# Kernel optimization log

Hardware: AMD Instinct MI355X
Metric: run time of the kernel (lower is better)

The kernel has to match this reference:

```python
"""Hybrid autoregressive decoder trunk: 4 post-norm (DeepNorm) layers.

Each layer: macaron half-step SwiGLU FFN -> token mixing -> macaron half-step SwiGLU FFN,
with x <- LayerNorm(alpha * x + sublayer(x)) around every sub-layer.
Even layers: one combined input projection feeding two parallel head groups,
  (A) DSA-style sparse attention (lightweight indexer, top-k key selection, gathered keys) and
  (B) differential attention (two softmax maps per head, learned lambda);
  head outputs are concatenated into one output projection.
Odd layers: Conformer convolution module (pointwise+GLU, causal depthwise conv width 31,
  LayerNorm over channels, swish, pointwise).
A T5-style learned relative-position bias (32 log-spaced buckets per head, one table shared
by all layers) is added to the softmax logits of mixers A and B.

Input  x: (BATCH, SEQ, D_MODEL) float32
Output  : (BATCH, SEQ, D_MODEL)
"""
import math
import jax, jax.numpy as jnp
from jax import lax
import numpy as np

D_MODEL = 1024
BATCH = 2
SEQ = 8192
DEPTH = 4

HA = 8
DA = 64
HI = 8
DI = 64
TOPK_MAX = 256
HB = 4
DB = 64
CONV_W = 31
D_FF = 2816
NUM_BUCKETS = 32
MAX_DISTANCE = 128
QBLK = 128
ALPHA = (2 * DEPTH) ** 0.25
BETA = (8 * DEPTH) ** -0.25
LN_EPS = 1e-5
SPLITS = (HA * DA, HA * DA, HA * DA, HI * DI, DI, HI, HB * 2 * DB, HB * 2 * DB, HB * 2 * DB)
P_MIX = sum(SPLITS)


def layer_norm(x, g, b):
    xf = x.astype(jnp.float32)
    mu = jnp.mean(xf, axis=-1, keepdims=True)
    var = jnp.mean(jnp.square(xf - mu), axis=-1, keepdims=True)
    y = (xf - mu) * lax.rsqrt(var + LN_EPS)
    return (y * g.astype(jnp.float32) + b.astype(jnp.float32)).astype(x.dtype)


def rms_norm(x, g):
    xf = x.astype(jnp.float32)
    y = xf * lax.rsqrt(jnp.mean(jnp.square(xf), axis=-1, keepdims=True) + LN_EPS)
    return (y * g.astype(jnp.float32)).astype(x.dtype)


def swiglu_ffn(x, w_in, w_out):
    a, u = jnp.split(x @ w_in, 2, axis=-1)
    return (jax.nn.silu(a) * u) @ w_out


def t5_bucket(n):
    n = jnp.maximum(n, 0)
    max_exact = NUM_BUCKETS // 2
    nf = jnp.maximum(n, 1).astype(jnp.float32)
    large = max_exact + (jnp.log(nf / max_exact) / math.log(MAX_DISTANCE / max_exact)
                         * (NUM_BUCKETS - max_exact)).astype(jnp.int32)
    large = jnp.minimum(large, NUM_BUCKETS - 1)
    return jnp.where(n < max_exact, n, large)


def dsa_attention(q, k, v, iq, ik, iw, rel_bias):
    B, S = q.shape[0], q.shape[1]
    top_k = min(TOPK_MAX, S // 4)
    n_blocks = S // QBLK
    key_pos = jnp.arange(S)

    def block(i):
        t0 = i * QBLK
        qb = lax.dynamic_slice_in_dim(q, t0, QBLK, axis=1)
        iqb = lax.dynamic_slice_in_dim(iq, t0, QBLK, axis=1)
        iwb = lax.dynamic_slice_in_dim(iw, t0, QBLK, axis=1)
        qpos = t0 + jnp.arange(QBLK)
        causal = key_pos[None, :] <= qpos[:, None]
        idx_logits = jnp.einsum('bqhd,bsd->bqhs', iqb, ik) * (DI ** -0.5)
        score = jnp.einsum('bqh,bqhs->bqs', iwb, jax.nn.relu(idx_logits))
        score = jnp.where(causal[None], score.astype(jnp.float32), -jnp.inf)
        _, sel = lax.top_k(score, top_k)
        valid = sel <= qpos[None, :, None]
        k_sel = jax.vmap(lambda kk, ss: kk[ss])(k, sel)
        v_sel = jax.vmap(lambda vv, ss: vv[ss])(v, sel)
        logits = jnp.einsum('bqhd,bqkhd->bhqk', qb, k_sel).astype(jnp.float32) * (DA ** -0.5)
        bias = rel_bias[t5_bucket(qpos[None, :, None] - sel)]
        logits = logits + jnp.transpose(bias, (0, 3, 1, 2)).astype(jnp.float32)
        logits = jnp.where(valid[:, None], logits, -jnp.inf)
        p = jax.nn.softmax(logits, axis=-1).astype(v.dtype)
        return jnp.einsum('bhqk,bqkhd->bqhd', p, v_sel)

    out = lax.map(block, jnp.arange(n_blocks))
    return jnp.transpose(out, (1, 0, 2, 3, 4)).reshape(B, S, HA, DA)


def diff_attention(q, k, v, lam_full, rel_bias):
    B, S = q.shape[0], q.shape[1]
    n_blocks = S // QBLK
    key_pos = jnp.arange(S)

    def block(i):
        t0 = i * QBLK
        qb = lax.dynamic_slice_in_dim(q, t0, QBLK, axis=1)
        qpos = t0 + jnp.arange(QBLK)
        causal = key_pos[None, :] <= qpos[:, None]
        logits = jnp.einsum('bqhmd,bshmd->bhmqs', qb, k).astype(jnp.float32) * (DB ** -0.5)
        bias = rel_bias[t5_bucket(qpos[:, None] - key_pos[None, :])]
        logits = logits + jnp.transpose(bias, (2, 0, 1))[None, :, None].astype(jnp.float32)
        logits = jnp.where(causal[None, None, None], logits, -jnp.inf)
        p = jax.nn.softmax(logits, axis=-1)
        attn = (p[:, :, 0] - lam_full * p[:, :, 1]).astype(v.dtype)
        return jnp.einsum('bhqs,bshe->bqhe', attn, v)

    out = lax.map(block, jnp.arange(n_blocks))
    return jnp.transpose(out, (1, 0, 2, 3, 4)).reshape(B, S, HB, 2 * DB)


def attention_mixer(x, w_in, ik_g, ik_b, lam, subln_g, w_out, rel_bias, layer_idx):
    B, S, _ = x.shape
    h = x @ w_in
    qa, ka, va, iq, ik, iw, qb, kb, vb = jnp.split(h, np.cumsum(SPLITS)[:-1].tolist(), axis=-1)
    ik = layer_norm(ik, ik_g, ik_b)
    iw = iw * (HI ** -0.5)
    o_a = dsa_attention(qa.reshape(B, S, HA, DA), ka.reshape(B, S, HA, DA), va.reshape(B, S, HA, DA),
                        iq.reshape(B, S, HI, DI), ik, iw, rel_bias[:, :HA])
    lam_init = 0.8 - 0.6 * math.exp(-0.3 * layer_idx)
    lamf = lam.astype(jnp.float32)
    lam_full = jnp.exp(jnp.sum(lamf[0] * lamf[1])) - jnp.exp(jnp.sum(lamf[2] * lamf[3])) + lam_init
    o_b = diff_attention(qb.reshape(B, S, HB, 2, DB), kb.reshape(B, S, HB, 2, DB),
                         vb.reshape(B, S, HB, 2 * DB), lam_full, rel_bias[:, HA:])
    o_b = rms_norm(o_b, subln_g) * (1.0 - lam_init)
    o = jnp.concatenate([o_a.reshape(B, S, HA * DA), o_b.reshape(B, S, HB * 2 * DB)], axis=-1)
    return o @ w_out


def conv_module(x, w_in, dw, dw_b, g, b, w_out):
    h = x @ w_in
    a, gate = jnp.split(h, 2, axis=-1)
    h = a * jax.nn.sigmoid(gate)
    h = lax.conv_general_dilated(h, dw[:, None, :].astype(h.dtype), window_strides=(1,),
                                 padding=[(CONV_W - 1, 0)],
                                 dimension_numbers=('NWC', 'WIO', 'NWC'),
                                 feature_group_count=D_MODEL) + dw_b
    h = jax.nn.silu(layer_norm(h, g, b))
    return h @ w_out


def setup_inputs(seed: int = 0) -> dict:
    key = jax.random.key(seed)
    ks = jax.random.split(key, 24)
    n_even = (DEPTH + 1) // 2
    n_odd = DEPTH // 2
    D = D_MODEL
    f32 = jnp.float32
    nrm = lambda k, shape, s: (jax.random.normal(k, shape, f32) * s)
    return {
        "x": nrm(ks[0], (BATCH, SEQ, D), 1.0),
        "ffn_in": nrm(ks[1], (DEPTH, 2, D, 2 * D_FF), D ** -0.5),
        "ffn_out": nrm(ks[2], (DEPTH, 2, D_FF, D), BETA * D_FF ** -0.5),
        "ln_g": 1.0 + nrm(ks[3], (DEPTH, 3, D), 0.02),
        "ln_b": nrm(ks[4], (DEPTH, 3, D), 0.02),
        "rel_bias": nrm(ks[5], (NUM_BUCKETS, HA + HB), 0.5),
        "mix_w_in": nrm(ks[6], (n_even, D, P_MIX), D ** -0.5),
        "idx_k_g": 1.0 + nrm(ks[7], (n_even, DI), 0.02),
        "idx_k_b": nrm(ks[8], (n_even, DI), 0.02),
        "diff_lambda": nrm(ks[9], (n_even, 4, DB), 0.1),
        "diff_subln_g": 1.0 + nrm(ks[10], (n_even, 2 * DB), 0.02),
        "mix_w_out": nrm(ks[11], (n_even, D, D), BETA * D ** -0.5),
        "conv_w_in": nrm(ks[12], (n_odd, D, 2 * D), D ** -0.5),
        "conv_dw": nrm(ks[13], (n_odd, CONV_W, D), CONV_W ** -0.5),
        "conv_dw_b": nrm(ks[14], (n_odd, D), 0.02),
        "conv_ln_g": 1.0 + nrm(ks[15], (n_odd, D), 0.02),
        "conv_ln_b": nrm(ks[16], (n_odd, D), 0.02),
        "conv_w_out": nrm(ks[17], (n_odd, D, D), BETA * D ** -0.5),
    }


def reference(x, ffn_in, ffn_out, ln_g, ln_b, rel_bias, mix_w_in, idx_k_g, idx_k_b,
              diff_lambda, diff_subln_g, mix_w_out, conv_w_in, conv_dw, conv_dw_b,
              conv_ln_g, conv_ln_b, conv_w_out):
    for l in range(DEPTH):
        j = l // 2
        x = layer_norm(ALPHA * x + 0.5 * swiglu_ffn(x, ffn_in[l, 0], ffn_out[l, 0]), ln_g[l, 0], ln_b[l, 0])
        if l % 2 == 0:
            m = attention_mixer(x, mix_w_in[j], idx_k_g[j], idx_k_b[j], diff_lambda[j],
                                diff_subln_g[j], mix_w_out[j], rel_bias, l)
        else:
            m = conv_module(x, conv_w_in[j], conv_dw[j], conv_dw_b[j], conv_ln_g[j],
                            conv_ln_b[j], conv_w_out[j])
        x = layer_norm(ALPHA * x + m, ln_g[l, 1], ln_b[l, 1])
        x = layer_norm(ALPHA * x + 0.5 * swiglu_ffn(x, ffn_in[l, 1], ffn_out[l, 1]), ln_g[l, 2], ln_b[l, 2])
    return x
```

## Files before the change

### kernel.hip

```cpp
#include <hip/hip_runtime.h>
#include <hip/hip_cooperative_groups.h>
#include <cstdio>
#include <cstdint>
#include <cmath>
namespace cg = cooperative_groups;
namespace pg8 {
#define PG8_LAS __attribute__((address_space(3)))
typedef unsigned short bf16_t;
typedef short bf16x8 __attribute__((ext_vector_type(8)));
typedef float f32x4 __attribute__((ext_vector_type(4)));
typedef unsigned u32x4 __attribute__((ext_vector_type(4)));
constexpr int BM = 256, BK = 64, HALF = 128, HTB = HALF * BK * 2  , STAGE_BYTES = 8 * HTB, NXCD = 8, WGM = 8;

__host__ __device__ __forceinline__ int lds_byte(int r, int c) { const int st = (r >> 4) * 2 + (c >> 5), rr = r & 15, cc = c & 31, ob = rr * 64 + cc * 2; return st * 1024 + (ob ^ (((ob >> 9) & 1) << 5)); }
__host__ __device__ __forceinline__ void stage_rc(int b, int& R, int& C) { const int st = b / 1024, sb = b % 1024, swz = sb ^ (((sb >> 9) & 1) << 5); R = (st >> 1) * 16 + swz / 64; C = (st & 1) * 32 + (swz % 64) / 2; }
__host__ __device__ __forceinline__ int perm32(int rho) { const int n = rho >> 4, i = rho & 15; return 8 * (i >> 2) + 4 * n + (i & 3); }

struct Unit { int pm, pn; };
struct Gemm { const bf16_t* A; const bf16_t* Bt; int M, N, K; };

struct StaticOrder {
    int nM, nN, nwg, G, c;
    __host__ __device__ void init(int M, int N, int G_, int c_) { nM = M / BM; nN = N / BM; nwg = nM * nN; G = G_; c = c_; }
    __host__ __device__ bool next(int i, Unit& u) const {
// ... 282 lines not shown
}
__device__ __forceinline__ void transpose_item(const float* W, int K, int N, bf16* WT, int mode, LAS float* scr, int item, int lane) {
    const int nblk = (N + 31) / 32, kb = item / nblk, nb = item % nblk, k0 = 64 * kb, n0 = 32 * nb;
    const int nr = n0 + (lane & 31);
#pragma unroll 8
    for (int i = 0; i < 32; ++i) { const int kk = 2 * i + (lane >> 5); scr[kk * 33 + (lane & 31)] = nr < N ? W[(size_t)(k0 + kk) * N + nr] : 0.f; }
    asm volatile("s_waitcnt lgkmcnt(0)" ::: "memory");
    const int c = lane & 7;
#pragma unroll
    for (int j = 0; j < 4; ++j) { const int n = (lane >> 3) + 8 * j; const LAS float* s = scr + (8 * c) * 33 + n;
        u32x4 o; o.x = pk2(s[0 * 33], s[1 * 33]); o.y = pk2(s[2 * 33], s[3 * 33]); o.z = pk2(s[4 * 33], s[5 * 33]); o.w = pk2(s[6 * 33], s[7 * 33]);
        if (n0 + n < N) *(u32x4*)(WT + (size_t)dest_row(n0 + n, mode, N / 2) * K + k0 + 8 * c) = o; }
    asm volatile("s_waitcnt lgkmcnt(0)" ::: "memory");
}
__device__ __forceinline__ void prologue_phase(const Params& p, unsigned char* lds) {
    const int tid = launder_tid(), lane = tid & 63, wave = __builtin_amdgcn_readfirstlane(tid >> 6);
    LAS float* scr = (LAS float*)((LAS unsigned char*)lds + wave * 16384);
    const int gw = blockIdx.x * NWAVES + wave, NGW = gridDim.x * NWAVES;
    unsigned char* ws = p.ws;
    constexpr int I_FI = (1024 / 64) * (5632 / 32), I_FO = (2816 / 64) * (1024 / 32), I_MI = (1024 / 64) * ((PMIX + 31) / 32), I_SQ = (1024 / 64) * (1024 / 32), I_CI = (1024 / 64) * (2048 / 32);
    constexpr int T_FI = 8 * I_FI, T_FO = 8 * I_FO, T_MI = 2 * I_MI, T_MO = 2 * I_SQ, T_CI = 2 * I_CI, T_CO = 2 * I_SQ;
    constexpr int NITEMS = T_FI + T_FO + T_MI + T_MO + T_CI + T_CO;
    for (int it = gw; it < NITEMS; it += NGW) {
        int r = it;
        if (r < T_FI) { const int w = r / I_FI; transpose_item(p.in[1] + (size_t)w * 1024 * 5632, 1024, 5632, (bf16*)(ws + WS_WFI + w * SZ_WFI), 1, scr, r % I_FI, lane); continue; } r -= T_FI;
        if (r < T_FO) { const int w = r / I_FO; transpose_item(p.in[2] + (size_t)w * 2816 * 1024, 2816, 1024, (bf16*)(ws + WS_WFO + w * SZ_WFO), 0, scr, r % I_FO, lane); continue; } r -= T_FO;
        if (r < T_MI) { const int w = r / I_MI; transpose_item(p.in[6] + (size_t)w * 1024 * PMIX, 1024, PMIX, (bf16*)(ws + WS_WMI + w * SZ_WMI), 2, scr, r % I_MI, lane); continue; } r -= T_MI;
        if (r < T_MO) { const int w = r / I_SQ; transpose_item(p.in[11] + (size_t)w * 1024 * 1024, 1024, 1024, (bf16*)(ws + WS_WMO + w * SZ_WMO), 0, scr, r % I_SQ, lane); continue; } r -= T_MO;
        if (r < T_CI) { const int w = r / I_CI; transpose_item(p.in[12] + (size_t)w * 1024 * 2048, 1024, 2048, (bf16*)(ws + WS_WCI + w * SZ_WCI), 1, scr, r % I_CI, lane); continue; } r -= T_CI;
        { const int w = r / I_SQ; transpose_item(p.in[17] + (size_t)w * 1024 * 1024, 1024, 1024, (bf16*)(ws + WS_WCO + w * SZ_WCO), 0, scr, r % I_SQ, lane); }
    }
    const float* x = p.in[0]; bf16* xb = (bf16*)(ws + WS_XB);
    for (int m = gw; m < MTOK; m += NGW) {
        const f32x4* xr = (const f32x4*)(x + (size_t)m * DM) + lane; u32x2* o = (u32x2*)(xb + (size_t)m * DM) + lane;
#pragma unroll
        for (int j = 0; j < 4; ++j) { const f32x4 v = xr[64 * j]; u32x2 w; w.x = pk2(v.x, v.y); w.y = pk2(v.z, v.w); o[64 * j] = w; }
    }
}
__device__ __forceinline__ void ln_phase(const float* Y, const float* g, const float* bta, float* X, bf16* XB) {
    const int tid = launder_tid(), lane = tid & 63, wave = __builtin_amdgcn_readfirstlane(tid >> 6);
    const int gw = blockIdx.x * NWAVES + wave, NGW = gridDim.x * NWAVES;
    f32x4 gv[4], bv[4];
#pragma unroll
    for (int j = 0; j < 4; ++j) { gv[j] = ((const f32x4*)g)[lane + 64 * j]; bv[j] = ((const f32x4*)bta)[lane + 64 * j]; }
    for (int m = gw; m < MTOK; m += NGW) {
        const f32x4* yr = (const f32x4*)(Y + (size_t)m * DM) + lane;
        f32x4 v[4]; float s = 0.f;
#pragma unroll
        for (int j = 0; j < 4; ++j) { v[j] = yr[64 * j]; s += (v[j].x + v[j].y) + (v[j].z + v[j].w); }
        const float mean = wave_sum(s) * (1.f / DM); float s2 = 0.f;
#pragma unroll
        for (int j = 0; j < 4; ++j) { v[j] = v[j] - mean; s2 += (v[j].x * v[j].x + v[j].y * v[j].y) + (v[j].z * v[j].z + v[j].w * v[j].w); }
        const float rstd = 1.0f / sqrtf(wave_sum(s2) * (1.f / DM) + LN_EPS);
        f32x4* xo = (f32x4*)(X + (size_t)m * DM) + lane; u32x2* bo = (u32x2*)(XB + (size_t)m * DM) + lane;
#pragma unroll
        for (int j = 0; j < 4; ++j) { const f32x4 o = v[j] * rstd * gv[j] + bv[j]; xo[64 * j] = o; u32x2 w; w.x = pk2(o.x, o.y); w.y = pk2(o.z, o.w); bo[64 * j] = w; }
    }
}
__device__ __forceinline__ void ikln_phase(const bf16* P, const float* g, const float* bta, bf16* IK) {
    const int gt = blockIdx.x * NTHREADS + launder_tid(), NT = gridDim.x * NTHREADS;
    for (int m = gt; m < MTOK; m += NT) {
        const u32x4* src = (const u32x4*)(P + (size_t)m * PW + COL_IK);
        float v[64]; float s = 0.f;
#pragma unroll
        for (int c = 0; c < 8; ++c) { const u32x4 w = src[c];
            v[8 * c + 0] = bflo(w.x); v[8 * c + 1] = bfhi(w.x); v[8 * c + 2] = bflo(w.y); v[8 * c + 3] = bfhi(w.y);
            v[8 * c + 4] = bflo(w.z); v[8 * c + 5] = bfhi(w.z); v[8 * c + 6] = bflo(w.w); v[8 * c + 7] = bfhi(w.w); }
#pragma unroll
        for (int i = 0; i < 64; ++i) s += v[i];
        const float mean = s * (1.f / 64.f); float s2 = 0.f;
#pragma unroll
        for (int i = 0; i < 64; ++i) { v[i] -= mean; s2 += v[i] * v[i]; }
        const float rstd = 1.0f / sqrtf(s2 * (1.f / 64.f) + LN_EPS);
        u32x4* dst = (u32x4*)(IK + (size_t)m * 64);
#pragma unroll
        for (int c = 0; c < 8; ++c) { u32x4 w;
            w.x = pk2(v[8 * c + 0] * rstd * g[8 * c + 0] + bta[8 * c + 0], v[8 * c + 1] * rstd * g[8 * c + 1] + bta[8 * c + 1]);
            w.y = pk2(v[8 * c + 2] * rstd * g[8 * c + 2] + bta[8 * c + 2], v[8 * c + 3] * rstd * g[8 * c + 3] + bta[8 * c + 3]);
            w.z = pk2(v[8 * c + 4] * rstd * g[8 * c + 4] + bta[8 * c + 4], v[8 * c + 5] * rstd * g[8 * c + 5] + bta[8 * c + 5]);
            w.w = pk2(v[8 * c + 6] * rstd * g[8 * c + 6] + bta[8 * c + 6], v[8 * c + 7] * rstd * g[8 * c + 7] + bta[8 * c + 7]);
            dst[c] = w; }
    }
}
__device__ __forceinline__ void conv_phase(const bf16* U, const float* dw, const float* dwb, const float* g, const float* bta, bf16* V) {
    const int tid = launder_tid(), lane = tid & 63, wave = __builtin_amdgcn_readfirstlane(tid >> 6);
    const int gw = blockIdx.x * NWAVES + wave, NGW = gridDim.x * NWAVES;
    for (int m = gw; m < MTOK; m += NGW) {
        const int t = m & (SEQ - 1);
        float acc[16];
#pragma unroll
        for (int jj = 0; jj < 2; ++jj) { const int c0 = lane * 8 + 512 * jj; const f32x4 b0 = *(const f32x4*)(dwb + c0), b1 = *(const f32x4*)(dwb + c0 + 4);
            acc[8 * jj + 0] = b0.x; acc[8 * jj + 1] = b0.y; acc[8 * jj + 2] = b0.z; acc[8 * jj + 3] = b0.w; acc[8 * jj + 4] = b1.x; acc[8 * jj + 5] = b1.y; acc[8 * jj + 6] = b1.z; acc[8 * jj + 7] = b1.w; }
        const int j0 = t >= 30 ? 0 : 30 - t;
        for (int j = j0; j < 31; ++j) {
            const bf16* urow = U + (size_t)(m - 30 + j) * DM; const float* wrow = dw + (size_t)j * DM;
#pragma unroll
            for (int jj = 0; jj < 2; ++jj) { const int c0 = lane * 8 + 512 * jj; const u32x4 u = *(const u32x4*)(urow + c0); const f32x4 w0 = *(const f32x4*)(wrow + c0), w1 = *(const f32x4*)(wrow + c0 + 4);
                acc[8 * jj + 0] += bflo(u.x) * w0.x; acc[8 * jj + 1] += bfhi(u.x) * w0.y; acc[8 * jj + 2] += bflo(u.y) * w0.z; acc[8 * jj + 3] += bfhi(u.y) * w0.w;
                acc[8 * jj + 4] += bflo(u.z) * w1.x; acc[8 * jj + 5] += bfhi(u.z) * w1.y; acc[8 * jj + 6] += bflo(u.w) * w1.z; acc[8 * jj + 7] += bfhi(u.w) * w1.w; }
        }
        float s = 0.f;
#pragma unroll
        for (int i = 0; i < 16; ++i) s += acc[i];
        const float mean = wave_sum(s) * (1.f / DM); float s2 = 0.f;
#pragma unroll
        for (int i = 0; i < 16; ++i) { acc[i] -= mean; s2 += acc[i] * acc[i]; }
        const float rstd = 1.0f / sqrtf(wave_sum(s2) * (1.f / DM) + LN_EPS);
#pragma unroll
        for (int jj = 0; jj < 2; ++jj) { const int c0 = lane * 8 + 512 * jj; float o[8];
#pragma unroll
            for (int e = 0; e < 8; ++e) { const float y = acc[8 * jj + e] * rstd * g[c0 + e] + bta[c0 + e]; o[e] = y * pg8::sigmoidf_fast(y); }
            u32x4 w; w.x = pk2(o[0], o[1]); w.y = pk2(o[2], o[3]); w.z = pk2(o[4], o[5]); w.w = pk2(o[6], o[7]);
            *(u32x4*)(V + (size_t)m * DM + c0) = w; }
    }
}
__device__ __forceinline__ int t5_bucket(int n) {
    if (n < 16) return n;
    int v = 16 + (int)(logf((float)n / 16.0f) / logf(8.0f) * 16.0f);
    return v < 31 ? v : 31;
}
__device__ __forceinline__ unsigned cvtpk(float lo, float hi) { typedef float f2 __attribute__((ext_vector_type(2))); typedef __bf16 b2 __attribute__((ext_vector_type(2))); f2 v = {lo, hi}; b2 b = __builtin_convertvector(v, b2); return __builtin_bit_cast(unsigned, b); }
__device__ __forceinline__ bf16x8 pack8(const f32x16& x, int s) {
    u32x4 p; p.x = cvtpk(x[8 * s + 0], x[8 * s + 1]); p.y = cvtpk(x[8 * s + 2], x[8 * s + 3]); p.z = cvtpk(x[8 * s + 4], x[8 * s + 5]); p.w = cvtpk(x[8 * s + 6], x[8 * s + 7]);
    return __builtin_bit_cast(bf16x8, p);
}
typedef short v4i16_t __attribute__((ext_vector_type(4)));
__device__ __forceinline__ s16x4 vtr(const LAS unsigned char* p) { return __builtin_bit_cast(s16x4, __builtin_amdgcn_ds_read_tr16_b64_v4i16((LAS v4i16_t*)p)); }

__device__ __forceinline__ void diff_unit(unsigned char* ldsg, const bf16* P, bf16* O, int b, int h, int qb, float lam_full, float oscale, const float* subg) {
    LAS unsigned char* lds = (LAS unsigned char*)ldsg;
    const int tid = launder_tid(), lane = tid & 63, wid = __builtin_amdgcn_readfirstlane(tid >> 6), r32 = lane & 31, hi = lane >> 5;
    const int map = wid >> 2, qs = wid & 3;
    const int q0 = qb * 128, qmin = q0 + qs * 32, myq = qmin + r32;
    const size_t rowbase = (size_t)b * SEQ;
    constexpr int RS = 272, TILE = 64 * RS;
    LAS float* wsf = (LAS float*)(lds + 4 * TILE) + wid * 32;
    const LAS float* lut = (const LAS float*)(lds + LDS_LUT) + (8 + h) * 129;
    bf16x8 qr[4];
    { const bf16* qp = P + (rowbase + myq) * PW + COL_QB + h * 128 + map * 64 + hi * 8;
#pragma unroll
      for (int d0 = 0; d0 < 4; ++d0) qr[d0] = *(const bf16x8*)(qp + d0 * 16); }
    const int NT = 2 * qb + 2;
    f32x16 o[4];
#pragma unroll
    for (int d = 0; d < 4; ++d)
#pragma unroll
        for (int i = 0; i < 16; ++i) o[d][i] = 0.f;
    float mrun = -INFINITY, lrun = 0.f;
    const float SC = 0.125f * LOG2E;
    const int lrow0 = tid >> 4, lc16 = tid & 15;
    const bf16* kg = P + (rowbase + lrow0) * PW + COL_KB + h * 128 + lc16 * 8;
    const bf16* vg = P + (rowbase + lrow0) * PW + COL_VB + h * 128 + lc16 * 8;
    u32x4 kr[2], vr[2];
#pragma unroll
    for (int i = 0; i < 2; ++i) { kr[i] = *(const u32x4*)(kg + (size_t)(32 * i) * PW); vr[i] = *(const u32x4*)(vg + (size_t)(32 * i) * PW); }
    const int q4 = (lane & 15) >> 2;
    const int vcol = (16 * ((lane >> 4) & 1) + 4 * (lane & 3)) * 2;
    for (int t = 0; t < NT; ++t) {
        const int buf = t & 1;
        LAS unsigned char* Kb = lds + buf * TILE; LAS unsigned char* Vb = lds + (2 + buf) * TILE;
#pragma unroll
        for (int i = 0; i < 2; ++i) { *(LAS u32x4*)(Kb + (lrow0 + 32 * i) * RS + lc16 * 16) = kr[i]; *(LAS u32x4*)(Vb + (lrow0 + 32 * i) * RS + lc16 * 16) = vr[i]; }
        __syncthreads();
        if (t + 1 < NT) {
#pragma unroll
            for (int i = 0; i < 2; ++i) { kr[i] = *(const u32x4*)(kg + (size_t)(64 * (t + 1) + 32 * i) * PW); vr[i] = *(const u32x4*)(vg + (size_t)(64 * (t + 1) + 32 * i) * PW); }
        }
        const int kb0 = 64 * t;
        if (kb0 > qmin + 31) continue;
        f32x16 p0, p1;
#pragma unroll
        for (int i = 0; i < 16; ++i) { p0[i] = 0.f; p1[i] = 0.f; }
#pragma unroll
        for (int d0 = 0; d0 < 4; ++d0) {
            const bf16x8 a0 = *(const LAS bf16x8*)(Kb + r32 * RS + (map * 64 + d0 * 16 + hi * 8) * 2);
            const bf16x8 a1 = *(const LAS bf16x8*)(Kb + (32 + r32) * RS + (map * 64 + d0 * 16 + hi * 8) * 2);
            p0 = __builtin_amdgcn_mfma_f32_32x32x16_bf16(a0, qr[d0], p0, 0, 0, 0);
            p1 = __builtin_amdgcn_mfma_f32_32x32x16_bf16(a1, qr[d0], p1, 0, 0, 0);
        }
        if (qmin - (kb0 + 63) >= 128) {
            const float c = lut[128];
#pragma unroll
            for (int i = 0; i < 16; ++i) { p0[i] = p0[i] * SC + c; p1[i] = p1[i] * SC + c; }
        } else {
#pragma unroll
            for (int i = 0; i < 16; ++i) {
                const int n0 = myq - (kb0 + crow(i, hi)), n1 = n0 - 32;
                const float b0 = lut[n0 < 0 ? 0 : (n0 > 128 ? 128 : n0)], b1 = lut[n1 < 0 ? 0 : (n1 > 128 ? 128 : n1)];
                p0[i] = n0 < 0 ? -INFINITY : p0[i] * SC + b0; p1[i] = n1 < 0 ? -INFINITY : p1[i] * SC + b1;
            }
        }
        float rm = fmaxf(p0[0], p1[0]);
#pragma unroll
        for (int i = 1; i < 16; ++i) rm = fmaxf(rm, fmaxf(p0[i], p1[i]));
        rm = fmaxf(rm, __shfl_xor(rm, 32));
        const float mnew = fmaxf(mrun, rm);
        const float f = __builtin_amdgcn_exp2f(mrun - mnew);
// ... 64 lines not shown
                 : "+v"(a0), "+v"(a1), "=&s"(m) : "v"(k0), "v"(k1), "v"(c) : "vcc");
}
template <int NREG>
__device__ __forceinline__ void select_query(const float* row, int t, int lane, unsigned long long* brow64) {
    unsigned k[NREG];
#pragma unroll
    for (int r = 0; r < NREG; ++r) k[r] = __builtin_bit_cast(unsigned, row[r * 64 + lane]);
#pragma unroll
    for (int r = 0; r < NREG; ++r) {
        const unsigned u = k[r]; unsigned key = u ^ ((unsigned)((int)u >> 31) | 0x80000000u);
        const int tl = t - r * 64;
        if (tl < 63) asm volatile("v_cmp_lt_i32_e32 vcc, %1, %2\n\ts_nop 1\n\tv_cndmask_b32_e64 %0, %0, 0, vcc" : "+v"(key) : "s"(tl), "v"(lane) : "vcc");
        k[r] = key;
    }
    unsigned pth = 1u, ptie = 0u; int need = 0, cgt = 0;
    if (t >= 256) {
        pth = 0u; int cntge = 0;
        for (int bit = 31; bit >= 0; --bit) {
            const unsigned c = pth | (1u << bit);
            int c0 = 0, c1 = 0;
#pragma unroll
            for (int r = 0; r < NREG; r += 2) cnt_ge2(c0, c1, k[r], k[r + 1], c);
            const int cnt = wave_sum_i(c0 + c1);
            if (cnt >= 256) { pth = c; cntge = cnt; }
            if (cnt == 256) break;
        }
        if (cntge != 256) {
            int c0 = 0, c1 = 0;
#pragma unroll
            for (int r = 0; r < NREG; r += 2) cnt_ge2(c0, c1, k[r], k[r + 1], pth + 1u);
            cgt = wave_sum_i(c0 + c1); need = 256 - cgt; ptie = pth; pth = pth + 1u;
        }
    }
    {
        unsigned w0lo = 0u, w0hi = 0u, w1lo = 0u, w1hi = 0u;
#define WL1(r) { if constexpr ((r) < NREG) { const unsigned long long m0 = __ballot(k[(r) < NREG ? (r) : 0] >= pth); \
                asm volatile("s_nop 1\n\tv_writelane_b32 %0, %1, " #r : "+v"(w0lo) : "s"((unsigned)m0)); asm volatile("v_writelane_b32 %0, %1, " #r : "+v"(w0hi) : "s"((unsigned)(m0 >> 32))); } \
            if constexpr ((r) + 64 < NREG) { const unsigned long long m1 = __ballot(k[(r) + 64 < NREG ? (r) + 64 : 0] >= pth); \
                asm volatile("s_nop 1\n\tv_writelane_b32 %0, %1, " #r : "+v"(w1lo) : "s"((unsigned)m1)); asm volatile("v_writelane_b32 %0, %1, " #r : "+v"(w1hi) : "s"((unsigned)(m1 >> 32))); } \
            __builtin_amdgcn_sched_barrier(0); }
        WL1(0) WL1(1) WL1(2) WL1(3) WL1(4) WL1(5) WL1(6) WL1(7) WL1(8) WL1(9)
        WL1(10) WL1(11) WL1(12) WL1(13) WL1(14) WL1(15) WL1(16) WL1(17) WL1(18) WL1(19)
        WL1(20) WL1(21) WL1(22) WL1(23) WL1(24) WL1(25) WL1(26) WL1(27) WL1(28) WL1(29)
        WL1(30) WL1(31) WL1(32) WL1(33) WL1(34) WL1(35) WL1(36) WL1(37) WL1(38) WL1(39)
        WL1(40) WL1(41) WL1(42) WL1(43) WL1(44) WL1(45) WL1(46) WL1(47) WL1(48) WL1(49)
        WL1(50) WL1(51) WL1(52) WL1(53) WL1(54) WL1(55) WL1(56) WL1(57) WL1(58) WL1(59)
        WL1(60) WL1(61) WL1(62) WL1(63)
#undef WL1
        u32x2* brow = (u32x2*)brow64;
        u32x2 v0; v0.x = w0lo; v0.y = w0hi; u32x2 v1; v1.x = w1lo; v1.y = w1hi;
        brow[lane] = v0; brow[64 + lane] = v1;
    }
    if (need > 0) {
        asm volatile("s_waitcnt vmcnt(0)" ::: "memory");
        int filled = 0;
#pragma unroll 1
        for (int r = 0; r * 64 <= t && filled < need; ++r) {
            const int s = r * 64 + lane; unsigned key = 0u;
            if (s <= t) { const unsigned u = __builtin_bit_cast(unsigned, row[s]); key = (u & 0x80000000u) ? ~u : (u | 0x80000000u); }
            const bool eq = key == ptie;
            const unsigned long long me = __ballot(eq);
            const int pe = filled + (int)__builtin_amdgcn_mbcnt_hi((unsigned)(me >> 32), __builtin_amdgcn_mbcnt_lo((unsigned)me, 0u));
            const unsigned long long take = __ballot(eq && pe < need);
            if (lane == 0 && take != 0ull) atomicOr(brow64 + r, take);
            filled += __popcll(me);
        }
    }
}
__device__ __forceinline__ void dsa_unit(unsigned char* ldsg, const bf16* P, const bf16* IK, unsigned long long* bits, float* scr, int b, int t0) {
    LAS unsigned char* lds = (LAS unsigned char*)ldsg;
    const int tid = launder_tid(), lane = tid & 63, wid = __builtin_amdgcn_readfirstlane(tid >> 6);
    const size_t rowbase = (size_t)b * SEQ;
    {
        const int c16 = lane & 15, g4 = lane >> 4;
        const bf16* qrow = P + (rowbase + t0 + c16) * PW;
        bf16x8 bq[8][2];
#pragma unroll
        for (int hh = 0; hh < 8; ++hh)
#pragma unroll
            for (int ks = 0; ks < 2; ++ks) bq[hh][ks] = *(const bf16x8*)(qrow + COL_IQ + hh * 64 + ks * 32 + 8 * g4);
        float w[8];
        { const u32x4 wv = *(const u32x4*)(qrow + COL_IW); w[0] = bflo(wv.x); w[1] = bfhi(wv.x); w[2] = bflo(wv.y); w[3] = bfhi(wv.y); w[4] = bflo(wv.z); w[5] = bfhi(wv.z); w[6] = bflo(wv.w); w[7] = bfhi(wv.w); }
        const int nkt = t0 / 16 + 1;
        for (int kt = wid; kt < nkt; kt += NWAVES) {
            const bf16* krow = IK + (rowbase + 16 * kt + c16) * 64 + 8 * g4;
            const bf16x8 a0 = *(const bf16x8*)krow, a1 = *(const bf16x8*)(krow + 32);
            f32x4 sc = {0.f, 0.f, 0.f, 0.f};
#pragma unroll
            for (int hh = 0; hh < 8; ++hh) {
                f32x4 z = {0.f, 0.f, 0.f, 0.f};
                z = __builtin_amdgcn_mfma_f32_16x16x32_bf16(a0, bq[hh][0], z, 0, 0, 0);
                z = __builtin_amdgcn_mfma_f32_16x16x32_bf16(a1, bq[hh][1], z, 0, 0, 0);
#pragma unroll
                for (int e = 0; e < 4; ++e) sc[e] += w[hh] * fmaxf(z[e], 0.f);
            }
            *(f32x4*)(scr + (size_t)c16 * SEQ + 16 * kt + 4 * g4) = sc;
        }
    }
    __syncthreads();
    __builtin_amdgcn_fence(__ATOMIC_ACQUIRE, "agent");
    for (int qq = wid; qq < 16; qq += NWAVES) {
        const int t = t0 + qq;
        const float* row = scr + (size_t)qq * SEQ;
        unsigned long long* brow64 = bits + (rowbase + t) * 128;
        const int nch = (t >> 6) + 1;
        if (nch <= 32) select_query<32>(row, t, lane, brow64);
        else if (nch <= 64) select_query<64>(row, t, lane, brow64);
        else if (nch <= 96) select_query<96>(row, t, lane, brow64);
        else select_query<128>(row, t, lane, brow64);
    }
    __syncthreads();
}

__device__ __forceinline__ void dsa_attn_unit(unsigned char* ldsg, const bf16* P, const unsigned long long* bits, bf16* O, int b, int h, int qb) {
    LAS unsigned char* lds = (LAS unsigned char*)ldsg;
    const int tid = launder_tid(), lane = tid & 63, wid = __builtin_amdgcn_readfirstlane(tid >> 6), r32 = lane & 31, hi = lane >> 5;
    const int q0 = qb * 256, qmin = q0 + wid * 32, myq = qmin + r32;
    const size_t rowbase = (size_t)b * SEQ;
    constexpr int RS = 144, TILE = 64 * RS;
    LAS float* wsf = (LAS float*)(lds + 4 * TILE) + wid * 32;
    const LAS float* lut = (const LAS float*)(lds + LDS_LUT) + h * 129;
    bf16x8 qr[4];
    { const bf16* qp = P + (rowbase + myq) * PW + COL_QA + h * 64 + hi * 8;
#pragma unroll
      for (int d0 = 0; d0 < 4; ++d0) qr[d0] = *(const bf16x8*)(qp + d0 * 16); }
    const int NT = 4 * qb + 4;
    f32x16 o[2];
#pragma unroll
    for (int d = 0; d < 2; ++d)
#pragma unroll
        for (int i = 0; i < 16; ++i) o[d][i] = 0.f;
    float mrun = -INFINITY, lrun = 0.f;
    const float SC = 0.125f * LOG2E;
    const int lrow = tid >> 3, lc16 = tid & 7;
    const bf16* kg = P + (rowbase + lrow) * PW + COL_KA + h * 64 + lc16 * 8;
    const bf16* vg = P + (rowbase + lrow) * PW + COL_VA + h * 64 + lc16 * 8;
    u32x4 kr = *(const u32x4*)kg, vr = *(const u32x4*)vg;
    const u32x2* brow = (const u32x2*)(bits + (rowbase + myq) * 128);
    u32x2 wnext = brow[0];
    const int q4 = (lane & 15) >> 2;
    const int vcol = (16 * ((lane >> 4) & 1) + 4 * (lane & 3)) * 2;
    for (int t = 0; t < NT; ++t) {
        const int buf = t & 1;
        LAS unsigned char* Kb = lds + buf * TILE; LAS unsigned char* Vb = lds + (2 + buf) * TILE;
        *(LAS u32x4*)(Kb + lrow * RS + lc16 * 16) = kr; *(LAS u32x4*)(Vb + lrow * RS + lc16 * 16) = vr;
        __syncthreads();
        const u32x2 w = wnext;
        if (t + 1 < NT) { kr = *(const u32x4*)(kg + (size_t)(64 * (t + 1)) * PW); vr = *(const u32x4*)(vg + (size_t)(64 * (t + 1)) * PW); wnext = brow[t + 1]; }
        const int kb0 = 64 * t;
        if (kb0 > qmin + 31) continue;
        if (!__any((w.x | w.y) != 0u)) continue;
        f32x16 p0, p1;
#pragma unroll
        for (int i = 0; i < 16; ++i) { p0[i] = 0.f; p1[i] = 0.f; }
#pragma unroll
        for (int d0 = 0; d0 < 4; ++d0) {
            const bf16x8 a0 = *(const LAS bf16x8*)(Kb + r32 * RS + (d0 * 16 + hi * 8) * 2);
            const bf16x8 a1 = *(const LAS bf16x8*)(Kb + (32 + r32) * RS + (d0 * 16 + hi * 8) * 2);
            p0 = __builtin_amdgcn_mfma_f32_32x32x16_bf16(a0, qr[d0], p0, 0, 0, 0);
            p1 = __builtin_amdgcn_mfma_f32_32x32x16_bf16(a1, qr[d0], p1, 0, 0, 0);
        }
        const unsigned wl = w.x >> (4 * hi), wh = w.y >> (4 * hi);
        if (qmin - (kb0 + 63) >= 128) {
            const float c = lut[128];
#pragma unroll
            for (int i = 0; i < 16; ++i) { const unsigned bm = 1u << ((i & 3) + 8 * (i >> 2));
                p0[i] = (wl & bm) ? p0[i] * SC + c : -INFINITY; p1[i] = (wh & bm) ? p1[i] * SC + c : -INFINITY; }
        } else {
#pragma unroll
            for (int i = 0; i < 16; ++i) { const unsigned bm = 1u << ((i & 3) + 8 * (i >> 2));
                const int n0 = myq - (kb0 + crow(i, hi)), n1 = n0 - 32;
                const float b0 = lut[n0 < 0 ? 0 : (n0 > 128 ? 128 : n0)], b1 = lut[n1 < 0 ? 0 : (n1 > 128 ? 128 : n1)];
                p0[i] = (wl & bm) ? p0[i] * SC + b0 : -INFINITY; p1[i] = (wh & bm) ? p1[i] * SC + b1 : -INFINITY; }
        }
        float rm = fmaxf(p0[0], p1[0]);
#pragma unroll
        for (int i = 1; i < 16; ++i) rm = fmaxf(rm, fmaxf(p0[i], p1[i]));
        rm = fmaxf(rm, __shfl_xor(rm, 32));
        const float mnew = fmaxf(mrun, rm);
// ... 123 lines not shown
    nloc = mine > 0u ? mine : 1u; nx = cnt > 0u ? cnt : 1u;
}

__device__ __forceinline__ void xcd_barrier(const XcdBarrier& b) {
    asm volatile("s_waitcnt vmcnt(0)" ::: "memory");
    __syncthreads();
    if (threadIdx.x == 0) {
        unsigned* bar = b.bar;
        __builtin_amdgcn_s_waitcnt(0);
        unsigned nloc = b.st[0], nx = b.st[1];
        if (nloc == 0u) { xcd_barrier_complete(bar, b.x, nloc, nx); b.st[0] = nloc; b.st[1] = nx; }
        const unsigned old = xb_add(&bar[XB_XSUB(b.x)], 1u);
        const unsigned gen = old / nloc;
        if (old + 1u == (gen + 1u) * nloc) {
            __builtin_amdgcn_fence(__ATOMIC_RELEASE, "agent");
            asm volatile("s_waitcnt vmcnt(0)" ::: "memory");
            const unsigned og = xb_add(&bar[XB_TOP], 1u);
            const unsigned tg = og / nx;
            if (og + 1u == (tg + 1u) * nx) xb_add(&bar[XB_TOPGEN], 1u);
            else XB_SPIN(xb_ld(&bar[XB_TOPGEN]) == tg, bar);
            __builtin_amdgcn_fence(__ATOMIC_ACQUIRE, "agent");
            xb_add(&bar[XB_XGEN(b.x)], 1u);
            asm volatile("s_waitcnt vmcnt(0)" ::: "memory");
        } else {
            XB_SPIN(xb_ld(&bar[XB_XGEN(b.x)]) == gen, bar);
            __builtin_amdgcn_fence(__ATOMIC_ACQUIRE, "agent");
            asm volatile("s_waitcnt vmcnt(0)" ::: "memory");
        }
    }
    __syncthreads();
}

__global__ void __launch_bounds__(NTHREADS, 2) fwd_kernel(Params p) {
    extern __shared__ __attribute__((aligned(16))) unsigned char lds[];
    cg::grid_group grid = cg::this_grid();
    volatile LAS unsigned* bst = (volatile LAS unsigned*)((LAS unsigned char*)lds + LDS_LUT + 7168);
    if (threadIdx.x == 0) { bst[0] = 0u; bst[1] = 0u; }
    __syncthreads();
    XcdBarrier xbar = xcd_barrier_post((unsigned*)(p.ws + WS_CTL), bst);
    unsigned char* ws = p.ws;
    bf16* XB = (bf16*)(ws + WS_XB); bf16* PB = (bf16*)(ws + WS_PB); float* Y = (float*)(ws + WS_Y);
    for (int ph = p.ph_lo; ph < p.ph_hi; ++ph) {
        if (ph > p.ph_lo) { if (ph == 1) grid.sync(); else xcd_barrier(xbar); for (int e_ = 0; e_ < DUP_SYNC; ++e_) xcd_barrier(xbar); }
        if (ph == 0) { for (int e_ = 0; e_ < DUP_PRO; ++e_) prologue_phase(p, lds); continue; }
        int l, s;
        if (ph < 13) { l = 0; s = ph - 1; } else if (ph < 23) { l = 1; s = ph - 13; } else if (ph < 35) { l = 2; s = ph - 23; } else { l = 3; s = ph - 35; }
        if (l & 1) s = (s < 4) ? s : (s == 4) ? 5 : s + 2;
        const int j = l >> 1;
        const float* base = (ph <= 2) ? p.in[0] : p.out;
        for (int rep_ = 0; rep_ < (((DUP_PH >> s) & 1) ? 2 : 1); ++rep_)
        if (s == 0 || s == 9) {
            const int f = (s == 9);
            pg8::Gemm g{XB, (const bf16*)(ws + WS_WFI + (size_t)(l * 2 + f) * SZ_WFI), MTOK, 5632, 1024}; pg8::StaticOrder S; S.init(MTOK, 5632, gridDim.x, blockIdx.x);
            pg8::EpiAct E{PB, DFF, 0};
            if (EN_GEMM1) pg8::gemm_phase<pg8::EpiAct, pg8::StaticOrder, true, true>((PG8_LAS unsigned char*)lds, g, S, E);
        } else if (s == 3 && (l & 1)) {
            pg8::Gemm g{XB, (const bf16*)(ws + WS_WCI + (size_t)j * SZ_WCI), MTOK, 2048, 1024}; pg8::StaticOrder S; S.init(MTOK, 2048, gridDim.x, blockIdx.x);
            pg8::EpiAct E{PB, DM, 1};
            if (EN_GEMM1) pg8::gemm_phase<pg8::EpiAct, pg8::StaticOrder, true, true>((PG8_LAS unsigned char*)lds, g, S, E);
        } else if (s == 1 || s == 10) {
            const int f = (s == 10);
            pg8::Gemm g{PB, (const bf16*)(ws + WS_WFO + (size_t)(l * 2 + f) * SZ_WFO), MTOK, DM, DFF}; pg8::StaticOrder S; S.init(MTOK, DM, gridDim.x, blockIdx.x);
            pg8::EpiRes E{base, Y, DM, ALPHA, 0.5f};
            if (EN_GEMM2) pg8::gemm_phase<pg8::EpiRes, pg8::StaticOrder, true, true>((PG8_LAS unsigned char*)lds, g, S, E);
        } else if (s == 7) {
            const bf16* Wt = (l & 1) ? (const bf16*)(ws + WS_WCO + (size_t)j * SZ_WCO) : (const bf16*)(ws + WS_WMO + (size_t)j * SZ_WMO);
            pg8::Gemm g{XB, Wt, MTOK, DM, DM}; pg8::StaticOrder S; S.init(MTOK, DM, gridDim.x, blockIdx.x);
            pg8::EpiRes E{base, Y, DM, ALPHA, 1.0f};
            if (EN_GEMM2) pg8::gemm_phase<pg8::EpiRes, pg8::StaticOrder, true, true>((PG8_LAS unsigned char*)lds, g, S, E);
        } else if (s == 3) {
            pg8::Gemm g{XB, (const bf16*)(ws + WS_WMI + (size_t)j * SZ_WMI), MTOK, PW, 1024}; pg8::StaticOrder S; S.init(MTOK, PW, gridDim.x, blockIdx.x);
            pg8::EpiBf16 E{PB, PW};
            if (EN_GEMM3) pg8::gemm_phase<pg8::EpiBf16, pg8::StaticOrder, true, true>((PG8_LAS unsigned char*)lds, g, S, E);
        } else if (s == 2 || s == 8 || s == 11) {
            const int which = (s == 2) ? 0 : (s == 8) ? 1 : 2;
            if (EN_LN) ln_phase(Y, p.in[3] + (size_t)(l * 3 + which) * DM, p.in[4] + (size_t)(l * 3 + which) * DM, p.out, XB);
        } else if (s == 4) {
            if (EN_IKLN) ikln_phase(PB, p.in[7] + (size_t)j * 64, p.in[8] + (size_t)j * 64, (bf16*)(ws + WS_IK));
        } else if (s == 5 && !(l & 1)) {
            att_phase(p, lds, l);
        } else if (s == 6) {
            attb_phase(p, lds);
        } else if (s == 5) {
            for (int e_ = 0; e_ < DUP_CONV; ++e_) conv_phase(PB, p.in[13] + (size_t)j * 31 * DM, p.in[14] + (size_t)j * DM, p.in[15] + (size_t)j * DM, p.in[16] + (size_t)j * DM, XB);
        }
    }
}
constexpr int NPHASES = 45;

#ifndef ONE_LAUNCH
#define ONE_LAUNCH 1
#endif
extern "C" void kernel_launch(void* const* d_in, const int* in_sizes, int n_in, void* d_out, int out_size, void* d_ws, size_t ws_size, hipStream_t stream) {
    static int grid = 0;
    if (grid == 0) {
        if (n_in != 18 || in_sizes[0] != MTOK * DM || out_size != MTOK * DM || ws_size < WS_END) { fprintf(stderr, "kernel_launch: unexpected shapes (n_in %d, in0 %d, out %d, ws %zu)\n", n_in, n_in > 0 ? in_sizes[0] : -1, out_size, ws_size); grid = -1; return; }
        int dev = 0, cus = 0, per_cu = 0;
        if (hipGetDevice(&dev) != hipSuccess || hipDeviceGetAttribute(&cus, hipDeviceAttributeMultiprocessorCount, dev) != hipSuccess) { grid = -1; return; }
        if (hipFuncSetAttribute((const void*)fwd_kernel, hipFuncAttributeMaxDynamicSharedMemorySize, LDS_BYTES) != hipSuccess) { fprintf(stderr, "kernel_launch: hipFuncSetAttribute failed\n"); grid = -1; return; }
        if (hipOccupancyMaxActiveBlocksPerMultiprocessor(&per_cu, (const void*)fwd_kernel, NTHREADS, LDS_BYTES) != hipSuccess || per_cu < 1) { fprintf(stderr, "kernel_launch: occupancy query gave %d\n", per_cu); per_cu = 1; }
        (void)hipGetLastError();
        grid = cus;
    }
    if (grid < 0) return;
    Params p{};
    for (int i = 0; i < 18; ++i) p.in[i] = (const float*)d_in[i];
    p.out = (float*)d_out; p.ws = (unsigned char*)d_ws;
    if (hipMemsetAsync((char*)d_ws + WS_CTL, 0, CTL_BYTES, stream) != hipSuccess) { fprintf(stderr, "kernel_launch: memset failed\n"); return; }
#if ONE_LAUNCH
    p.ph_lo = 0; p.ph_hi = NPHASES;
    void* args[] = {&p};
    hipError_t e = hipLaunchCooperativeKernel((const void*)fwd_kernel, dim3(grid), dim3(NTHREADS), args, LDS_BYTES, stream);
    if (e != hipSuccess) fprintf(stderr, "cooperative launch failed: %s (grid %d)\n", hipGetErrorString(e), grid);
#else
    for (int ph = 0; ph < NPHASES; ++ph) { p.ph_lo = ph; p.ph_hi = ph + 1; hipLaunchKernelGGL(fwd_kernel, dim3(grid), dim3(NTHREADS), LDS_BYTES, stream, p); }
#endif
}
```

Before: 5.870 ms.

## Tile depthwise conv over 8 tokens per wave with LDS weights; batch indexer key loads

The causal depthwise conv now stages all 31 weight rows in LDS and has each wave compute 8 consecutive tokens. Each input row is loaded once from global memory, prefetched one step ahead, and reused across up to 8 output tokens, replacing 31 global loads per token. Separately, the DSA indexer loop loads four key tiles up front before the MFMA work, to increase memory-level parallelism. This costs more registers (8x4 f32x4 accumulators) and adds block-wide barriers in the conv phase, which may lower occupancy.

```diff
diff --git a/kernel.hip b/kernel.hip
--- a/kernel.hip
+++ b/kernel.hip
@@ -388,37 +388,63 @@
             dst[c] = w; }
     }
 }
-__device__ __forceinline__ void conv_phase(const bf16* U, const float* dw, const float* dwb, const float* g, const float* bta, bf16* V) {
+__device__ __forceinline__ void conv_phase(unsigned char* ldsg, const bf16* U, const float* dw, const float* dwb, const float* g, const float* bta, bf16* V) {
     const int tid = launder_tid(), lane = tid & 63, wave = __builtin_amdgcn_readfirstlane(tid >> 6);
-    const int gw = blockIdx.x * NWAVES + wave, NGW = gridDim.x * NWAVES;
-    for (int m = gw; m < MTOK; m += NGW) {
-        const int t = m & (SEQ - 1);
-        float acc[16];
-#pragma unroll
-        for (int jj = 0; jj < 2; ++jj) { const int c0 = lane * 8 + 512 * jj; const f32x4 b0 = *(const f32x4*)(dwb + c0), b1 = *(const f32x4*)(dwb + c0 + 4);
-            acc[8 * jj + 0] = b0.x; acc[8 * jj + 1] = b0.y; acc[8 * jj + 2] = b0.z; acc[8 * jj + 3] = b0.w; acc[8 * jj + 4] = b1.x; acc[8 * jj + 5] = b1.y; acc[8 * jj + 6] = b1.z; acc[8 * jj + 7] = b1.w; }
-        const int j0 = t >= 30 ? 0 : 30 - t;
-        for (int j = j0; j < 31; ++j) {
-            const bf16* urow = U + (size_t)(m - 30 + j) * DM; const float* wrow = dw + (size_t)j * DM;
-#pragma unroll
-            for (int jj = 0; jj < 2; ++jj) { const int c0 = lane * 8 + 512 * jj; const u32x4 u = *(const u32x4*)(urow + c0); const f32x4 w0 = *(const f32x4*)(wrow + c0), w1 = *(const f32x4*)(wrow + c0 + 4);
-                acc[8 * jj + 0] += bflo(u.x) * w0.x; acc[8 * jj + 1] += bfhi(u.x) * w0.y; acc[8 * jj + 2] += bflo(u.y) * w0.z; acc[8 * jj + 3] += bfhi(u.y) * w0.w;
-                acc[8 * jj + 4] += bflo(u.z) * w1.x; acc[8 * jj + 5] += bfhi(u.z) * w1.y; acc[8 * jj + 6] += bflo(u.w) * w1.z; acc[8 * jj + 7] += bfhi(u.w) * w1.w; }
-        }
-        float s = 0.f;
-#pragma unroll
-        for (int i = 0; i < 16; ++i) s += acc[i];
-        const float mean = wave_sum(s) * (1.f / DM); float s2 = 0.f;
-#pragma unroll
-        for (int i = 0; i < 16; ++i) { acc[i] -= mean; s2 += acc[i] * acc[i]; }
-        const float rstd = 1.0f / sqrtf(wave_sum(s2) * (1.f / DM) + LN_EPS);
-#pragma unroll
-        for (int jj = 0; jj < 2; ++jj) { const int c0 = lane * 8 + 512 * jj; float o[8];
-#pragma unroll
-            for (int e = 0; e < 8; ++e) { const float y = acc[8 * jj + e] * rstd * g[c0 + e] + bta[c0 + e]; o[e] = y * pg8::sigmoidf_fast(y); }
-            u32x4 w; w.x = pk2(o[0], o[1]); w.y = pk2(o[2], o[3]); w.z = pk2(o[4], o[5]); w.w = pk2(o[6], o[7]);
-            *(u32x4*)(V + (size_t)m * DM + c0) = w; }
-    }
+    LAS f32x4* wl = (LAS f32x4*)ldsg;
+    for (int i = tid; i < 31 * 256; i += NTHREADS) wl[i] = ((const f32x4*)dw)[i];
+    __syncthreads();
+    for (int chunk = blockIdx.x; chunk < MTOK / 64; chunk += gridDim.x) {
+        const int mbase = chunk * 64 + wave * 8, tb = mbase & (SEQ - 1);
+        f32x4 acc[8][4];
+#pragma unroll
+        for (int q = 0; q < 4; ++q) { const f32x4 cb = ((const f32x4*)dwb)[64 * q + lane];
+#pragma unroll
+            for (int rr = 0; rr < 8; ++rr) acc[rr][q] = cb; }
+        const int i0 = tb >= 30 ? 0 : 30 - tb;
+        const u32x2* ubase = (const u32x2*)(U + (size_t)(mbase - 30) * DM) + lane;
+        u32x2 un[4];
+#pragma unroll
+        for (int q = 0; q < 4; ++q) un[q] = ubase[(size_t)i0 * (DM / 4) + 64 * q];
+#pragma unroll 1
+        for (int i = i0; i < 38; ++i) {
+            u32x2 uc[4];
+#pragma unroll
+            for (int q = 0; q < 4; ++q) uc[q] = un[q];
+            if (i + 1 < 38) {
+#pragma unroll
+                for (int q = 0; q < 4; ++q) un[q] = ubase[(size_t)(i + 1) * (DM / 4) + 64 * q];
+            }
+            f32x4 uf[4];
+#pragma unroll
+            for (int q = 0; q < 4; ++q) { uf[q].x = bflo(uc[q].x); uf[q].y = bfhi(uc[q].x); uf[q].z = bflo(uc[q].y); uf[q].w = bfhi(uc[q].y); }
+#pragma unroll
+            for (int rr = 0; rr < 8; ++rr) {
+                const int j = i - rr;
+                if (j >= 0 && j <= 30) {
+#pragma unroll
+                    for (int q = 0; q < 4; ++q) acc[rr][q] += uf[q] * wl[j * 256 + 64 * q + lane];
+                }
+            }
+        }
+        f32x4 gv[4], bv[4];
+#pragma unroll
+        for (int q = 0; q < 4; ++q) { gv[q] = ((const f32x4*)g)[64 * q + lane]; bv[q] = ((const f32x4*)bta)[64 * q + lane]; }
+#pragma unroll
+        for (int rr = 0; rr < 8; ++rr) {
+            float sm = 0.f;
+#pragma unroll
+            for (int q = 0; q < 4; ++q) sm += (acc[rr][q].x + acc[rr][q].y) + (acc[rr][q].z + acc[rr][q].w);
+            const float mean = wave_sum(sm) * (1.f / DM); float s2 = 0.f;
+#pragma unroll
+            for (int q = 0; q < 4; ++q) { acc[rr][q] = acc[rr][q] - mean; s2 += (acc[rr][q].x * acc[rr][q].x + acc[rr][q].y * acc[rr][q].y) + (acc[rr][q].z * acc[rr][q].z + acc[rr][q].w * acc[rr][q].w); }
+            const float rstd = 1.0f / sqrtf(wave_sum(s2) * (1.f / DM) + LN_EPS);
+            u32x2* vrow = (u32x2*)(V + (size_t)(mbase + rr) * DM) + lane;
+#pragma unroll
+            for (int q = 0; q < 4; ++q) { const f32x4 y = acc[rr][q] * rstd * gv[q] + bv[q];
+                u32x2 w; w.x = pk2(y.x * pg8::sigmoidf_fast(y.x), y.y * pg8::sigmoidf_fast(y.y)); w.y = pk2(y.z * pg8::sigmoidf_fast(y.z), y.w * pg8::sigmoidf_fast(y.w)); vrow[64 * q] = w; }
+        }
+    }
+    __syncthreads();
 }
 __device__ __forceinline__ int t5_bucket(int n) {
     if (n < 16) return n;
@@ -649,19 +675,25 @@
         float w[8];
         { const u32x4 wv = *(const u32x4*)(qrow + COL_IW); w[0] = bflo(wv.x); w[1] = bfhi(wv.x); w[2] = bflo(wv.y); w[3] = bfhi(wv.y); w[4] = bflo(wv.z); w[5] = bfhi(wv.z); w[6] = bflo(wv.w); w[7] = bfhi(wv.w); }
         const int nkt = t0 / 16 + 1;
-        for (int kt = wid; kt < nkt; kt += NWAVES) {
-            const bf16* krow = IK + (rowbase + 16 * kt + c16) * 64 + 8 * g4;
-            const bf16x8 a0 = *(const bf16x8*)krow, a1 = *(const bf16x8*)(krow + 32);
-            f32x4 sc = {0.f, 0.f, 0.f, 0.f};
-#pragma unroll
-            for (int hh = 0; hh < 8; ++hh) {
-                f32x4 z = {0.f, 0.f, 0.f, 0.f};
-                z = __builtin_amdgcn_mfma_f32_16x16x32_bf16(a0, bq[hh][0], z, 0, 0, 0);
-                z = __builtin_amdgcn_mfma_f32_16x16x32_bf16(a1, bq[hh][1], z, 0, 0, 0);
-#pragma unroll
-                for (int e = 0; e < 4; ++e) sc[e] += w[hh] * fmaxf(z[e], 0.f);
+        for (int kt0 = wid; kt0 < nkt; kt0 += 4 * NWAVES) {
+            bf16x8 a0[4], a1[4];
+#pragma unroll
+            for (int u = 0; u < 4; ++u) { int kt = kt0 + u * NWAVES; kt = kt < nkt ? kt : nkt - 1;
+                const bf16* krow = IK + (rowbase + 16 * kt + c16) * 64 + 8 * g4; a0[u] = *(const bf16x8*)krow; a1[u] = *(const bf16x8*)(krow + 32); }
+#pragma unroll
+            for (int u = 0; u < 4; ++u) {
+                const int kt = kt0 + u * NWAVES;
+                f32x4 sc = {0.f, 0.f, 0.f, 0.f};
+#pragma unroll
+                for (int hh = 0; hh < 8; ++hh) {
+                    f32x4 z = {0.f, 0.f, 0.f, 0.f};
+                    z = __builtin_amdgcn_mfma_f32_16x16x32_bf16(a0[u], bq[hh][0], z, 0, 0, 0);
+                    z = __builtin_amdgcn_mfma_f32_16x16x32_bf16(a1[u], bq[hh][1], z, 0, 0, 0);
+#pragma unroll
+                    for (int e = 0; e < 4; ++e) sc[e] += w[hh] * fmaxf(z[e], 0.f);
+                }
+                if (kt < nkt) *(f32x4*)(scr + (size_t)c16 * SEQ + 16 * kt + 4 * g4) = sc;
             }
-            *(f32x4*)(scr + (size_t)c16 * SEQ + 16 * kt + 4 * g4) = sc;
         }
     }
     __syncthreads();
@@ -951,7 +983,7 @@
         } else if (s == 6) {
             attb_phase(p, lds);
         } else if (s == 5) {
-            for (int e_ = 0; e_ < DUP_CONV; ++e_) conv_phase(PB, p.in[13] + (size_t)j * 31 * DM, p.in[14] + (size_t)j * DM, p.in[15] + (size_t)j * DM, p.in[16] + (size_t)j * DM, XB);
+            for (int e_ = 0; e_ < DUP_CONV; ++e_) conv_phase(lds, PB, p.in[13] + (size_t)j * 31 * DM, p.in[14] + (size_t)j * DM, p.in[15] + (size_t)j * DM, p.in[16] + (size_t)j * DM, XB);
         }
     }
 }
```

After: 5.720 ms. 2.6% less time.
